# Optimization experiments

Measured on AMD Instinct MI355X. Metric: run time of the kernel, lower is better.

Reference implementation:

```python
"""Hybrid decoder layer with parallel head groups (Hymba-style integration).

One layer (DEPTH = 1) over the residual stream x: (BATCH, SEQ, D_MODEL) float32.
  h   = RMSNorm(x)
  P   = h @ w_in            single combined input projection, columns partitioned into
        [NSA q | NSA k/v for compressed, selected, window branches | NSA branch gates | gMLP u,v]
  A   = native sparse attention head group (16 query heads, 4 KV groups, ALiBi, QK-norm)
  Bm  = chunked gMLP spatial-gating head group (8 channel groups, causal 128x128 mixing per group)
  x   = x + concat(A, Bm) @ w_out
  x   = x + ConvFFN(RMSNorm(x))   gated MLP with causal depthwise conv (width 3) before the activation
Output: (BATCH, SEQ, D_MODEL).
"""
import numpy as np
import jax
import jax.numpy as jnp
from jax import lax

D_MODEL = 2048
BATCH = 4
SEQ = 4096
DEPTH = 1

D_MIX = D_MODEL
NSA_HEADS = 16
NSA_KV_GROUPS = 4
NSA_REP = NSA_HEADS // NSA_KV_GROUPS
HEAD_DIM = 64
NSA_WIDTH = NSA_HEADS * HEAD_DIM
GMLP_WIDTH = D_MIX - NSA_WIDTH
GMLP_GROUPS = 8
GMLP_GROUP_DIM = GMLP_WIDTH // GMLP_GROUPS
GMLP_CHUNK = 128
CMP_BLOCK = 32
CMP_STRIDE = 16
CMP_HIDDEN = 256
SEL_BLOCK = 64
SEL_TOPK = 16
WINDOW = 512
Q_BLOCK = 128
N_BRANCH = 3
Q_COLS = NSA_WIDTH
KV_COLS = NSA_KV_GROUPS * HEAD_DIM
GATE_COLS = NSA_HEADS * N_BRANCH
IN_COLS = Q_COLS + 6 * KV_COLS + GATE_COLS + 2 * GMLP_WIDTH
D_FF = 5632
CONV_WIDTH = 3
NORM_EPS = 1e-6
LN_EPS = 1e-5
NEG_BIG = -1e30
SEL_BIG = 1e9


def _rms_norm(x, w):
    xf = x.astype(jnp.float32)
    y = xf * lax.rsqrt(jnp.mean(xf * xf, axis=-1, keepdims=True) + NORM_EPS)
    return (y * w.astype(jnp.float32)).astype(x.dtype)


def _layer_norm(x, w, b):
    xf = x.astype(jnp.float32)
    mu = jnp.mean(xf, axis=-1, keepdims=True)
    var = jnp.mean(jnp.square(xf - mu), axis=-1, keepdims=True)
    y = (xf - mu) * lax.rsqrt(var + LN_EPS)
    return (y * w.astype(jnp.float32) + b.astype(jnp.float32)).astype(x.dtype)


def _masked_softmax(s, mask):
    s = jnp.where(mask, s, NEG_BIG)
    m = jnp.max(s, axis=-1, keepdims=True)
    e = jnp.where(mask, jnp.exp(s - m), 0.0)
    return e / jnp.maximum(jnp.sum(e, axis=-1, keepdims=True), 1e-30)


def _alibi_slopes(n):
    return np.power(2.0, -8.0 * np.arange(1, n + 1) / n).astype(np.float32)


def _cmp_sel_overlap(n_cmp, n_sel):
    start = np.arange(n_cmp)[:, None] * CMP_STRIDE
    s0 = np.arange(n_sel)[None, :] * SEL_BLOCK
    return ((start < s0 + SEL_BLOCK) & (start + CMP_BLOCK > s0)).astype(np.float32)


def _compress(raw, idx, pos, w1, w2):
    blk = raw[:, idx] + pos[None, None, :, None, :]
    b, n, l, g, d = blk.shape
    blk = blk.transpose(0, 3, 1, 2, 4).reshape(b, g, n, l * d)
    return jax.nn.gelu(blk @ w1) @ w2


def _nsa(q, kc_raw, vc_raw, ks, vs, kw, vw, gate_logits, q_norm_w, k_norm_w, cmp_pos, cmp_w1, cmp_w2):
    B, T, _ = q.shape
    G, R, Dh = NSA_KV_GROUPS, NSA_REP, HEAD_DIM
    n_cmp = (T - CMP_BLOCK) // CMP_STRIDE + 1
    n_sel = T // SEL_BLOCK
    k_sel = min(SEL_TOPK, n_sel)
    n_qb = T // Q_BLOCK

    q = _rms_norm(q.reshape(B, T, NSA_HEADS, Dh), q_norm_w) * (Dh ** -0.5)
    q = q.reshape(B, T, G, R, Dh).transpose(0, 2, 3, 1, 4)
    gates = jax.nn.sigmoid(gate_logits.astype(jnp.float32))
    gates = gates.reshape(B, T, G, R, N_BRANCH).transpose(0, 2, 3, 1, 4)

    def kv_heads(a):
        return a.reshape(B, T, G, Dh)

    idx_c = np.arange(n_cmp)[:, None] * CMP_STRIDE + np.arange(CMP_BLOCK)[None, :]
    kc = _rms_norm(_compress(kv_heads(kc_raw), idx_c, cmp_pos[0], cmp_w1[0], cmp_w2[0]), k_norm_w[0])
    vc = _compress(kv_heads(vc_raw), idx_c, cmp_pos[1], cmp_w1[1], cmp_w2[1])
    cmp_end = jnp.asarray(idx_c[:, -1].astype(np.int32))
    cmp_center = jnp.asarray(idx_c.mean(axis=1).astype(np.float32))
    overlap = jnp.asarray(_cmp_sel_overlap(n_cmp, n_sel))

    ks = _rms_norm(kv_heads(ks), k_norm_w[1]).transpose(0, 2, 1, 3).reshape(B, G, n_sel, SEL_BLOCK, Dh)
    vs = kv_heads(vs).transpose(0, 2, 1, 3).reshape(B, G, n_sel, SEL_BLOCK, Dh)

    pad = ((0, 0), (0, 0), (WINDOW, 0), (0, 0))
    kw = jnp.pad(_rms_norm(kv_heads(kw), k_norm_w[2]).transpose(0, 2, 1, 3), pad)
    vw = jnp.pad(kv_heads(vw).transpose(0, 2, 1, 3), pad)

    slopes = jnp.asarray(_alibi_slopes(NSA_HEADS).reshape(G, R))[None, :, :, None, None]
    b_idx = jnp.arange(B)[:, None, None, None]
    g_idx = jnp.arange(G)[None, :, None, None]
    sel_off = jnp.arange(SEL_BLOCK, dtype=jnp.int32)
    win_off = jnp.arange(WINDOW + Q_BLOCK, dtype=jnp.int32)
    blk_ids = jnp.arange(n_sel, dtype=jnp.int32)

    def attend_block(qb):
        q0 = qb * Q_BLOCK
        qblk = lax.dynamic_slice_in_dim(q, q0, Q_BLOCK, axis=3)
        gblk = lax.dynamic_slice_in_dim(gates, q0, Q_BLOCK, axis=3)
        t = q0 + jnp.arange(Q_BLOCK, dtype=jnp.int32)
        tf = t.astype(jnp.float32)

        s_c = jnp.einsum('bgrqd,bgnd->bgrqn', qblk, kc).astype(jnp.float32)
        s_c = s_c - slopes * (tf[:, None] - cmp_center[None, :])
        p_c = _masked_softmax(s_c, cmp_end[None, :] <= t[:, None])
        o_c = jnp.einsum('bgrqn,bgnd->bgrqd', p_c.astype(vc.dtype), vc)

        imp = jnp.einsum('bgrqn,nj->bgqj', p_c, overlap)
        cur = t[:, None] // SEL_BLOCK
        valid = blk_ids[None, :] <= cur
        forced = (blk_ids[None, :] == 0) | (blk_ids[None, :] == cur) | (blk_ids[None, :] == cur - 1)
        score = jnp.where(valid, jnp.where(forced, SEL_BIG, imp), -SEL_BIG)
        top_val, top_idx = lax.top_k(score, k_sel)
        kg = ks[b_idx, g_idx, top_idx]
        vg = vs[b_idx, g_idx, top_idx]
        pos = top_idx[..., None] * SEL_BLOCK + sel_off
        m_s = (top_val > -0.5 * SEL_BIG)[..., None] & (pos <= t[:, None, None])
        s_s = jnp.einsum('bgrqd,bgqkld->bgrqkl', qblk, kg).astype(jnp.float32)
        s_s = s_s - slopes[..., None] * (tf[:, None, None] - pos.astype(jnp.float32))[:, :, None]
        n_keys = k_sel * SEL_BLOCK
        p_s = _masked_softmax(s_s.reshape(B, G, R, Q_BLOCK, n_keys),
                              m_s.reshape(B, G, 1, Q_BLOCK, n_keys)).reshape(s_s.shape)
        o_s = jnp.einsum('bgrqkl,bgqkld->bgrqd', p_s.astype(vg.dtype), vg)

        kwb = lax.dynamic_slice_in_dim(kw, q0, WINDOW + Q_BLOCK, axis=2)
        vwb = lax.dynamic_slice_in_dim(vw, q0, WINDOW + Q_BLOCK, axis=2)
        posw = q0 - WINDOW + win_off
        dist = t[:, None] - posw[None, :]
        m_w = (posw[None, :] >= 0) & (dist >= 0) & (dist < WINDOW)
        s_w = jnp.einsum('bgrqd,bgkd->bgrqk', qblk, kwb).astype(jnp.float32)
        s_w = s_w - slopes * dist.astype(jnp.float32)
        p_w = _masked_softmax(s_w, m_w)
        o_w = jnp.einsum('bgrqk,bgkd->bgrqd', p_w.astype(vwb.dtype), vwb)

        o = gblk[..., 0:1] * o_c + gblk[..., 1:2] * o_s + gblk[..., 2:3] * o_w
        return o.astype(q.dtype)

    out = lax.map(attend_block, jnp.arange(n_qb, dtype=jnp.int32))
    return out.transpose(1, 0, 4, 2, 3, 5).reshape(B, T, NSA_WIDTH)


def _spatial_gating(z, ln_w, ln_b, sw, sb):
    B, T, _ = z.shape
    u, v = jnp.split(jax.nn.gelu(z), 2, axis=-1)
    v = _layer_norm(v, ln_w, ln_b)
    v = v.reshape(B, T // GMLP_CHUNK, GMLP_CHUNK, GMLP_GROUPS, GMLP_GROUP_DIM)
    causal = jnp.tril(jnp.ones((GMLP_CHUNK, GMLP_CHUNK), dtype=bool))
    w = jnp.where(causal[None], sw, jnp.zeros_like(sw))
    v_mix = jnp.einsum('gts,bnsgc->bntgc', w, v) + sb.T[None, None, :, :, None]
    return u * v_mix.reshape(B, T, GMLP_WIDTH)


def _conv_ffn(x, w_up, conv_w, conv_b, w_down):
    h = x @ w_up
    T = h.shape[1]
    hp = jnp.pad(h, ((0, 0), (CONV_WIDTH - 1, 0), (0, 0)))
    h = conv_b + sum(conv_w[k] * hp[:, k:k + T] for k in range(CONV_WIDTH))
    gate, up = jnp.split(h, 2, axis=-1)
    return (jax.nn.silu(gate) * up) @ w_down


def setup_inputs(seed: int = 0) -> dict:
    key = jax.random.key(seed)
    ks = jax.random.split(key, 18)
    f32 = jnp.float32
    nrm = lambda k, shape, s: jax.random.normal(k, shape, f32) * s
    return {
        "x": nrm(ks[0], (BATCH, SEQ, D_MODEL), 1.0),
        "attn_norm_w": 1.0 + nrm(ks[1], (D_MODEL,), 0.02),
        "w_in": nrm(ks[2], (D_MODEL, IN_COLS), D_MODEL ** -0.5),
        "q_norm_w": 1.0 + nrm(ks[3], (HEAD_DIM,), 0.02),
        "k_norm_w": 1.0 + nrm(ks[4], (N_BRANCH, HEAD_DIM), 0.02),
        "cmp_pos": nrm(ks[5], (2, CMP_BLOCK, HEAD_DIM), 0.1),
        "cmp_w1": nrm(ks[6], (2, CMP_BLOCK * HEAD_DIM, CMP_HIDDEN), (CMP_BLOCK * HEAD_DIM) ** -0.5),
        "cmp_w2": nrm(ks[7], (2, CMP_HIDDEN, HEAD_DIM), CMP_HIDDEN ** -0.5),
        "gmlp_ln_w": 1.0 + nrm(ks[8], (GMLP_WIDTH,), 0.02),
        "gmlp_ln_b": nrm(ks[9], (GMLP_WIDTH,), 0.02),
        "spatial_w": nrm(ks[10], (GMLP_GROUPS, GMLP_CHUNK, GMLP_CHUNK), 0.5 * GMLP_CHUNK ** -0.5),
        "spatial_b": 1.0 + nrm(ks[11], (GMLP_GROUPS, GMLP_CHUNK), 0.1),
        "w_out": nrm(ks[12], (D_MIX, D_MODEL), D_MIX ** -0.5),
        "ffn_norm_w": 1.0 + nrm(ks[13], (D_MODEL,), 0.02),
        "w_up": nrm(ks[14], (D_MODEL, 2 * D_FF), D_MODEL ** -0.5),
        "conv_w": nrm(ks[15], (CONV_WIDTH, 2 * D_FF), CONV_WIDTH ** -0.5),
        "conv_b": nrm(ks[16], (2 * D_FF,), 0.02),
        "w_down": nrm(ks[17], (D_FF, D_MODEL), D_FF ** -0.5),
    }


def reference(x, attn_norm_w, w_in, q_norm_w, k_norm_w, cmp_pos, cmp_w1, cmp_w2, gmlp_ln_w, gmlp_ln_b,
              spatial_w, spatial_b, w_out, ffn_norm_w, w_up, conv_w, conv_b, w_down):
    splits = [int(c) for c in np.cumsum([Q_COLS] + [KV_COLS] * 6 + [GATE_COLS])]
    for _ in range(DEPTH):
        h = _rms_norm(x, attn_norm_w)
        proj = h @ w_in
        q, kc, vc, ksl, vsl, kwn, vwn, gl, z = jnp.split(proj, splits, axis=-1)
        a = _nsa(q, kc, vc, ksl, vsl, kwn, vwn, gl, q_norm_w, k_norm_w, cmp_pos, cmp_w1, cmp_w2)
        b = _spatial_gating(z, gmlp_ln_w, gmlp_ln_b, spatial_w, spatial_b)
        x = x + jnp.concatenate([a, b], axis=-1) @ w_out
        x = x + _conv_ffn(_rms_norm(x, ffn_norm_w), w_up, conv_w, conv_b, w_down)
    return x
```

## Files before the change

kernel.hip:

```cpp
#include <hip/hip_runtime.h>
#include <cstdio>
#include <cstdint>

constexpr int D_MODEL = 2048, BATCH = 4, SEQ = 4096, MTOK = BATCH * SEQ;
constexpr int IN_COLS = 4656, NPROJ = 4864;
constexpr int D_FF = 5632, N_UP = 2 * D_FF;
constexpr int NBG = 16;
constexpr size_t KVSZ = (size_t)NBG * SEQ * 64;
constexpr float LOG2E = 1.4426950408889634f;

constexpr size_t MiB = 1u << 20;
constexpr size_t WS_CTL = 0;
constexpr size_t WS_WIN = 1 * MiB, WS_WOUT = 20 * MiB, WS_WUP = 28 * MiB, WS_WDOWN = 72 * MiB, WS_W1C = 94 * MiB;
constexpr size_t WS_SMALL = 96 * MiB;
constexpr size_t SM_BIASP = 0, SM_BIAS1 = 65536, SM_R2 = 131072, SM_W2T = 196608  , SM_SWB = 262144  ;
constexpr size_t WS_XN = 97 * MiB;
constexpr size_t WS_Q = 161 * MiB;
constexpr size_t WS_KV6 = 193 * MiB;
constexpr size_t WS_U = 241 * MiB, WS_GV = 273 * MiB;
constexpr size_t WS_GATES = 305 * MiB;
constexpr size_t WS_VSTAT = 308 * MiB;
constexpr size_t WS_KC = 310 * MiB, WS_VC = 310 * MiB + 524288;
constexpr size_t WS_HC = 311 * MiB;
constexpr size_t WS_AB = 315 * MiB;
// ... 97 lines not shown
#pragma unroll
                    for (int bj = 0; bj < 2; ++bj) {
                        const f32x4 v0 = acc[ai][bj][m][0] * r * wv[bj][0], v1 = acc[ai][bj][m][1] * r * wv[bj][1];
                        u32x4 o; o.x = cvt_pk_bf16(v0[0], v0[1]); o.y = cvt_pk_bf16(v0[2], v0[3]); o.z = cvt_pk_bf16(v1[0], v1[1]); o.w = cvt_pk_bf16(v1[2], v1[3]);
                        *(u32x4*)(dst + 32 * bj) = o;
                    }
                }
        } else if (pn < 18) {
            const bool isv = pn >= 14; const int ct = isv ? pn - 14 : pn - 10;
            bf16_t* base = (isv ? GV : U) + ct * 256 + wc * 64 + 8 * fq;
#pragma unroll
            for (int ai = 0; ai < 2; ++ai)
#pragma unroll
                for (int m = 0; m < 4; ++m) {
                    const int row = row0 + ai * HALF + m * 16; float s1 = 0.f, s2 = 0.f;
#pragma unroll
                    for (int bj = 0; bj < 2; ++bj) {
                        f32x4 v0 = acc[ai][bj][m][0], v1 = acc[ai][bj][m][1];
#pragma unroll
                        for (int e = 0; e < 4; ++e) { v0[e] = gelu_tanh(v0[e]); v1[e] = gelu_tanh(v1[e]); s1 += v0[e] + v1[e]; s2 += v0[e] * v0[e] + v1[e] * v1[e]; }
                        u32x4 o; o.x = cvt_pk_bf16(v0[0], v0[1]); o.y = cvt_pk_bf16(v0[2], v0[3]); o.z = cvt_pk_bf16(v1[0], v1[1]); o.w = cvt_pk_bf16(v1[2], v1[3]);
                        *(u32x4*)(base + (size_t)row * 1024 + 32 * bj) = o;
                    }
                    if (isv) {
                        s1 += __shfl_xor(s1, 16); s1 += __shfl_xor(s1, 32); s2 += __shfl_xor(s2, 16); s2 += __shfl_xor(s2, 32);
                        if (fq == 0) { float* p = VSTAT + ((size_t)row * 16 + ct * 4 + wc) * 2; p[0] = s1; p[1] = s2; }
                    }
                }
        } else {
            if (wc == 0) {
#pragma unroll
                for (int ai = 0; ai < 2; ++ai)
#pragma unroll
                    for (int m = 0; m < 4; ++m) {
                        const int row = row0 + ai * HALF + m * 16;
#pragma unroll
                        for (int bj = 0; bj < 2; ++bj)
#pragma unroll
                            for (int n = 0; n < 2; ++n) {
                                const int L = 32 * bj + 8 * fq + 4 * n;
                                if (L < 48) { f32x4 v = acc[ai][bj][m][n]; f32x4 o; o[0] = sigmoidf_(v[0]); o[1] = sigmoidf_(v[1]); o[2] = sigmoidf_(v[2]); o[3] = sigmoidf_(v[3]); *(f32x4*)(GATES + (size_t)row * 48 + L) = o; }
                            }
                    }
            }
        }
    }
};
struct EpiCmp {
    static constexpr bool PERM = true, AFTER_DRAIN = false;
    bf16_t* HC; const float* bias1;
    __device__ __forceinline__ void operator()(const f32x4 (&acc)[2][2][4][2], const Unit& u, int wr, int wc, int fr, int fq) const {
        const int row0 = u.pm * BM + wr * 64 + fr, col0 = wc * 32 + 8 * fq;
        f32x4 bv[2][2];
#pragma unroll
        for (int bj = 0; bj < 2; ++bj)
#pragma unroll
            for (int n = 0; n < 2; ++n) bv[bj][n] = *(const f32x4*)(bias1 + u.pn * 256 + col0 + bj * HALF + 4 * n);
#pragma unroll
        for (int ai = 0; ai < 2; ++ai)
#pragma unroll
            for (int m = 0; m < 4; ++m) { bf16_t* rowp = HC + (size_t)(row0 + ai * HALF + m * 16) * 256 + col0;
#pragma unroll
                for (int bj = 0; bj < 2; ++bj) { f32x4 v0 = acc[ai][bj][m][0] + bv[bj][0], v1 = acc[ai][bj][m][1] + bv[bj][1];
#pragma unroll
                    for (int e = 0; e < 4; ++e) { v0[e] = gelu_tanh(v0[e]); v1[e] = gelu_tanh(v1[e]); }
                    u32x4 o; o.x = cvt_pk_bf16(v0[0], v0[1]); o.y = cvt_pk_bf16(v0[2], v0[3]); o.z = cvt_pk_bf16(v1[0], v1[1]); o.w = cvt_pk_bf16(v1[2], v1[3]);
                    *(u32x4*)(rowp + bj * HALF) = o; } }
    }
};
struct CmpOrder {
    int c, G;
    __device__ bool next(int i, Unit& u) const { const int L = i * G + c; if (L >= 32) return false; u.pm = L; u.pn = L >> 4; return true; }
    __device__ __forceinline__ void a_ready(const Unit&) const {}
    __device__ __forceinline__ void done(const Unit&) const {}
};
struct EpiRes1 {
    static constexpr bool PERM = false, AFTER_DRAIN = false;
    const float* x; float* out; bf16_t* X1b; float* SSQ;
    __device__ __forceinline__ void operator()(const f32x4 (&acc)[2][2][4][2], const Unit& u, int wr, int wc, int fr, int fq) const {
        const int row0 = u.pm * BM + wr * 64 + fr, col0 = u.pn * BM + wc * 32 + 4 * fq;
#pragma unroll
        for (int ai = 0; ai < 2; ++ai)
#pragma unroll
            for (int m = 0; m < 4; ++m) { const int row = row0 + ai * HALF + m * 16; const size_t off = (size_t)row * D_MODEL + col0; float ss = 0.f;
#pragma unroll
                for (int bj = 0; bj < 2; ++bj)
#pragma unroll
                    for (int n = 0; n < 2; ++n) { const size_t o2 = off + bj * HALF + n * 16; const f32x4 v = *(const f32x4*)(x + o2) + acc[ai][bj][m][n];
                        ss += (v[0] * v[0] + v[1] * v[1]) + (v[2] * v[2] + v[3] * v[3]);
                        u32x2_t w; w.x = cvt_pk_bf16(v[0], v[1]); w.y = cvt_pk_bf16(v[2], v[3]); *(u32x2_t*)(X1b + o2) = w; }
                ss += __shfl_xor(ss, 16); ss += __shfl_xor(ss, 32);
                if (fq == 0) SSQ[(size_t)row * 32 + u.pn * 4 + wc] = ss; }
    }
};
struct EpiUpV1 {
    static constexpr bool PERM = true, AFTER_DRAIN = false;
    bf16_t* HID; const float* R2;
    __device__ __forceinline__ void operator()(const f32x4 (&acc)[2][2][4][2], const Unit& u, int wr, int wc, int fr, int fq) const {
        const int row0 = u.pm * BM + wr * 64 + fr, col0 = u.pn * BM + wc * 32 + 8 * fq;
#pragma unroll
        for (int ai = 0; ai < 2; ++ai)
#pragma unroll
            for (int m = 0; m < 4; ++m) { const int row = row0 + ai * HALF + m * 16; const float r = R2[row]; bf16_t* rowp = HID + (size_t)row * N_UP + col0;
#pragma unroll
                for (int bj = 0; bj < 2; ++bj) { const f32x4 v0 = acc[ai][bj][m][0] * r, v1 = acc[ai][bj][m][1] * r;
                    u32x4 o; o.x = cvt_pk_bf16(v0[0], v0[1]); o.y = cvt_pk_bf16(v0[2], v0[3]); o.z = cvt_pk_bf16(v1[0], v1[1]); o.w = cvt_pk_bf16(v1[2], v1[3]);
                    *(u32x4*)(rowp + bj * HALF) = o; } }
    }
};
struct EpiDown {
    static constexpr bool PERM = false, AFTER_DRAIN = false;
    float* out; const bf16_t* X1b;
    __device__ __forceinline__ void operator()(const f32x4 (&acc)[2][2][4][2], const Unit& u, int wr, int wc, int fr, int fq) const {
        const int row0 = u.pm * BM + wr * 64 + fr, col0 = u.pn * BM + wc * 32 + 4 * fq;
#pragma unroll
        for (int ai = 0; ai < 2; ++ai)
#pragma unroll
            for (int m = 0; m < 4; ++m) { const size_t off = (size_t)(row0 + ai * HALF + m * 16) * D_MODEL + col0;
#pragma unroll
                for (int bj = 0; bj < 2; ++bj)
#pragma unroll
                    for (int n = 0; n < 2; ++n) { const u32x2_t w = *(const u32x2_t*)(X1b + off + bj * HALF + n * 16);
                        f32x4 v; v[0] = __uint_as_float(w.x << 16); v[1] = __uint_as_float(w.x & 0xffff0000u); v[2] = __uint_as_float(w.y << 16); v[3] = __uint_as_float(w.y & 0xffff0000u);
                        *(f32x4*)(out + off + bj * HALF + n * 16) = v + acc[ai][bj][m][n]; } }
    }
};
__device__ __forceinline__ unsigned f2bf_(float f) { unsigned u = __float_as_uint(f); return (u + 0x7fffu + ((u >> 16) & 1u)) >> 16; }
struct EpiUpConv {
    static constexpr bool PERM = true, AFTER_DRAIN = false;
    bf16_t* G; const float* R2; const float* cw; const float* cb; float* HLAST; float* FIRST; PG8_LAS unsigned char* xlds;
    __device__ __forceinline__ void operator()(const f32x4 (&acc)[2][2][4][2], const Unit& u, int wr, int wc, int fr_in, int fq_in) const {
        (void)fr_in; (void)fq_in;
        unsigned z_ = 0u; asm volatile("" : "+v"(z_));
        const int lane_ = (int)__builtin_amdgcn_mbcnt_hi(~0u, __builtin_amdgcn_mbcnt_lo(~0u, z_)); const int fr = lane_ & 15, fq = lane_ >> 4;
        const int row0 = u.pm * BM + wr * 64 + fr;
        PG8_LAS float* X = (PG8_LAS float*)xlds;
        const unsigned tile = (unsigned)(u.pm * (N_UP / 256) + u.pn);
        if (fr >= 14) {
#pragma unroll
            for (int ai = 0; ai < 2; ++ai) { const int sg = 2 * ai + wr; const float r3 = R2[row0 + ai * HALF + 48];
#pragma unroll
                for (int bj = 0; bj < 2; ++bj)
#pragma unroll
                    for (int n = 0; n < 2; ++n) { const f32x4 h = acc[ai][bj][3][n] * r3;
                        *(PG8_LAS f32x4*)(X + ((sg * 4 + wc) * 2 + (fr - 14)) * 64 + bj * 32 + 8 * fq + 4 * n) = h;
                        if (ai == 1 && wr == 1) *(f32x4*)(HLAST + (unsigned)((tile * 2 + (fr - 14)) * 256 + bj * HALF + wc * 32 + 8 * fq + 4 * n)) = h; } }
        }
        PG8_LAS float* R2L = X + 3072;
        PG8_LAS float* Wl = X + 2048;
        { const int t_ = (wr * 4 + wc) * 64 + fq * 16 + fr;
#pragma unroll
          for (int i2 = 0; i2 < 2; ++i2) { const int i = t_ + 512 * i2, k = i >> 8, p = i & 255, c = (p < 128 ? 0 : D_FF - 128) + u.pn * 128 + p;
              Wl[i] = k < 3 ? cw[(unsigned)(k * N_UP + c)] : cb[(unsigned)c]; }
          if (t_ < 256) R2L[t_] = R2[u.pm * BM + t_]; }
        asm volatile("s_waitcnt vmcnt(0) lgkmcnt(0)" ::: "memory"); __builtin_amdgcn_s_barrier(); asm volatile("" ::: "memory");
        const int cbase = u.pn * 128 + wc * 32 + 8 * fq;
        const bool seq_start = (u.pm & 15) == 0;
#pragma unroll
        for (int ai = 0; ai < 2; ++ai) {
            const int sg = 2 * ai + wr;
            float rs[4];
#pragma unroll
            for (int m = 0; m < 4; ++m) rs[m] = R2L[wr * 64 + fr + ai * HALF + m * 16];
            const bool defer = (ai == 0) && (wr == 0) && !seq_start && (fr < 2);
#pragma unroll
            for (int n = 0; n < 2; ++n) {
                unsigned pk[4][2];
#pragma unroll
                for (int e = 0; e < 4; ++e) {
                    asm volatile("" ::: "memory"); __builtin_amdgcn_sched_barrier(0);
                    PG8_LAS const float* wp = Wl + wc * 32 + 8 * fq + 4 * n + e;
                    const float wg0 = wp[0], wg1 = wp[256], wg2 = wp[512], bg = wp[768], wu0 = wp[128], wu1 = wp[384], wu2 = wp[640], bu = wp[896];
                    float hg1 = 0.f, hg2 = 0.f, hu1 = 0.f, hu2 = 0.f;
                    if (ai == 1 || wr == 1) { PG8_LAS const float* xp = X + (((sg - 1) * 4 + wc) * 2) * 64 + 8 * fq + 4 * n + e; hg2 = xp[0]; hg1 = xp[64]; hu2 = xp[32]; hu1 = xp[96]; }
                    float ag = hg1, bgp = fr == 0 ? hg2 : hg1, au = hu1, bup = fr == 0 ? hu2 : hu1;
#pragma unroll
                    for (int m = 0; m < 4; ++m) {
                        const float vg = acc[ai][0][m][n][e] * rs[m], vu = acc[ai][1][m][n][e] * rs[m];
                        const float rg1 = __uint_as_float(__builtin_amdgcn_update_dpp(0u, __float_as_uint(vg), 0x121, 0xf, 0xf, false)), rg2 = __uint_as_float(__builtin_amdgcn_update_dpp(0u, __float_as_uint(vg), 0x122, 0xf, 0xf, false));
                        const float ru1 = __uint_as_float(__builtin_amdgcn_update_dpp(0u, __float_as_uint(vu), 0x121, 0xf, 0xf, false)), ru2 = __uint_as_float(__builtin_amdgcn_update_dpp(0u, __float_as_uint(vu), 0x122, 0xf, 0xf, false));
                        const float pg1 = fr >= 1 ? rg1 : ag, pg2 = fr >= 2 ? rg2 : bgp, pu1 = fr >= 1 ? ru1 : au, pu2 = fr >= 2 ? ru2 : bup;
                        const float cg = bg + wg0 * pg2 + wg1 * pg1 + wg2 * vg, cu = bu + wu0 * pu2 + wu1 * pu1 + wu2 * vu;
                        if (m == 0 && defer) { float* fp = FIRST + (unsigned)((tile * 2 + fr) * 256 + wc * 32 + 8 * fq + 4 * n + e); fp[0] = cg; fp[HALF] = cu; }
                        const unsigned hb = cvt_pk_bf16(cg * sigmoidf_(cg) * cu, 0.f);
                        if ((e & 1) == 0) pk[m][e >> 1] = hb; else pk[m][e >> 1] |= hb << 16;
                        ag = rg1; bgp = rg2; au = ru1; bup = ru2;
                    }
                }
#pragma unroll
                for (int m = 0; m < 4; ++m)
                    if (!(m == 0 && defer)) { u32x2_t o; o.x = pk[m][0]; o.y = pk[m][1]; *(u32x2_t*)(G + (unsigned)((row0 + ai * HALF + m * 16) * D_FF + cbase + 4 * n)) = o; }
            }
        }
    }
};
template <class Epi, class Sched, bool ALIGN_EPI = false, bool SP2 = false>
__device__ __forceinline__ void gemm_phase(PG8_LAS unsigned char* lds, const Gemm g, const Sched& S, const Epi& E, const int wave_s) {
    const int tid = fresh_tid(wave_s), wid = wave_s, lane = tid & 63,
          wr = wid >> 2, wc = wid & 3, fr = lane & 15, fq = lane >> 4;
    const int K = g.K, nt = K / BK;
    unsigned voffA[2], voffB[2];
#pragma unroll
    for (int i = 0; i < 2; ++i) { int R, C; stage_rc(tid * 16 + i * 8192, R, C); const int Rb = Epi::PERM ? ((R & ~31) + perm32(R & 31)) : R;
        voffA[i] = (unsigned)(R * g.lda + C) * 2u; voffB[i] = (unsigned)(Rb * K + C) * 2u; }
    const size_t kstep = (size_t)(BK * 2);
    const size_t hstepA = (size_t)HALF * g.lda * 2, hstepB = (size_t)HALF * K * 2;
    const size_t tstepA = 2 * hstepA, tstepB = 2 * hstepB;
// ... 193 lines not shown
        for (int k = 0; k < 64; ++k) { const f32x4_t w = ((const f32x4_t*)(w1 + (size_t)k * 256))[lane]; a += w * pp[k]; }
        ((f32x4_t*)(BIASP + (size_t)it * 256))[lane] = a;
    }
}

__device__ __forceinline__ void bias1_stage(unsigned char* ws, int idx  ) {
    const float* BIASP = (const float*)(ws + WS_SMALL + SM_BIASP); float* BIAS1 = (float*)(ws + WS_SMALL + SM_BIAS1);
    const int kv = idx >> 8, j = idx & 255; float s = 0.f;
    for (int kc = 0; kc < 32; ++kc) s += BIASP[(size_t)(kv * 32 + kc) * 256 + j];
    BIAS1[idx] = s;
}
__device__ __forceinline__ void cmp2_row(const Ptrs& P, int R, int lane) {
    unsigned char* ws = P.ws; const bf16_t* HC = (const bf16_t*)(ws + WS_HC);
    const int kv = R >> 12, rr = R & 4095, n = rr & 255;
    bf16_t* dst = (bf16_t*)(ws + (kv ? WS_VC : WS_KC)) + (size_t)rr * 64 + lane;
    if (n == 255) { *dst = 0; return; }
    const float* w2 = P.in[7] + (size_t)kv * 256 * 64;
    const u32x2_t hr = *(const u32x2_t*)(HC + (size_t)R * 256 + 4 * lane);
    float h[4] = {__uint_as_float(hr.x << 16), __uint_as_float(hr.x & 0xffff0000u), __uint_as_float(hr.y << 16), __uint_as_float(hr.y & 0xffff0000u)};
    float o = 0.f;
    for (int jj = 0; jj < 64; ++jj) {
#pragma unroll
        for (int i = 0; i < 4; ++i) o += __shfl(h[i], jj) * w2[(size_t)(4 * jj + i) * 64 + lane];
    }
    if (kv == 0) { const float ss = wave_sum(o * o); o *= __builtin_amdgcn_rsqf(ss * (1.0f / 64.0f) + 1e-6f) * P.in[4][lane]; }
    *dst = (bf16_t)f2bf(o);
}

__device__ __forceinline__ void gmlp_unit_v1(const Ptrs& P, LAS unsigned char* lds, int unit, const int wave_s) {
    unsigned char* ws = P.ws; const int tid = fresh_tid(wave_s);
    const int g = unit & 7, chunk = (unit >> 3) & 31, b = unit >> 8; const int m0 = b * SEQ + chunk * 128;
    LAS float* vn = (LAS float*)lds; LAS float* Wl = (LAS float*)(lds + 65536); LAS float* st = (LAS float*)(lds + 131072);
    const bf16_t* GV = (const bf16_t*)(ws + WS_GV); const bf16_t* U = (const bf16_t*)(ws + WS_U); const float* VSTAT = (const float*)(ws + WS_VSTAT);
    bf16_t* AB = (bf16_t*)(ws + WS_AB);
    const float* ln_w = P.in[8]; const float* ln_b = P.in[9]; const float* sw = P.in[10]; const float* sb = P.in[11];
    if (tid < 128) { const float* p = VSTAT + (size_t)(m0 + tid) * 32; float s1 = 0.f, s2 = 0.f;
#pragma unroll
        for (int i = 0; i < 16; ++i) { s1 += p[2 * i]; s2 += p[2 * i + 1]; }
        const float mean = s1 * (1.0f / 1024.0f); float var = s2 * (1.0f / 1024.0f) - mean * mean; var = var < 0.f ? 0.f : var;
        st[2 * tid] = mean; st[2 * tid + 1] = __builtin_amdgcn_rsqf(var + 1e-5f); }
    for (int i = 0; i < 32; ++i) { const int idx = tid + 512 * i, t = idx >> 7, s = idx & 127; Wl[idx] = (s <= t) ? sw[(size_t)g * 16384 + idx] : 0.f; }
    __syncthreads();
#pragma unroll
    for (int i = 0; i < 4; ++i) { const int idx = tid + 512 * i, s = idx >> 4, c8 = idx & 15;
        const u32x4_t raw = *(const u32x4_t*)(GV + (size_t)(m0 + s) * 1024 + g * 128 + 8 * c8); float f[8]; unpack8(raw, f);
        const float mean = st[2 * s], rstd = st[2 * s + 1];
#pragma unroll
        for (int e = 0; e < 8; ++e) { const int c = g * 128 + 8 * c8 + e; vn[s * 128 + 8 * c8 + e] = (f[e] - mean) * rstd * ln_w[c] + ln_b[c]; } }
    __syncthreads();
    const int c = tid & 127, tq = tid >> 7;
    for (int i = 0; i < 8; ++i) {
        const int t0 = 4 * (tq + 4 * i); float a0 = 0.f, a1 = 0.f, a2 = 0.f, a3 = 0.f;
        for (int s4 = 0; s4 <= t0; s4 += 4) {
            const f32x4_t w0 = *(const LAS f32x4_t*)(Wl + (t0 + 0) * 128 + s4), w1 = *(const LAS f32x4_t*)(Wl + (t0 + 1) * 128 + s4), w2 = *(const LAS f32x4_t*)(Wl + (t0 + 2) * 128 + s4), w3 = *(const LAS f32x4_t*)(Wl + (t0 + 3) * 128 + s4);
#pragma unroll
            for (int k = 0; k < 4; ++k) { const float v = vn[(s4 + k) * 128 + c]; a0 += w0[k] * v; a1 += w1[k] * v; a2 += w2[k] * v; a3 += w3[k] * v; }
        }
        const float av[4] = {a0, a1, a2, a3};
#pragma unroll
        for (int k = 0; k < 4; ++k) { const int t = t0 + k; const size_t row = (size_t)(m0 + t);
            const float uu = bf2f(U[row * 1024 + g * 128 + c]); AB[row * 2048 + 1024 + g * 128 + c] = (bf16_t)f2bf(uu * (av[k] + sb[g * 128 + t])); }
    }
    __syncthreads();
}

__device__ __forceinline__ void conv_item(const Ptrs& P, int b, int idx) {
    const int t = idx / 704, c8 = idx % 704, c0 = 8 * c8, j = c0 >> 7, i0 = c0 & 127;
    const bf16_t* HID = (const bf16_t*)(P.ws + WS_HID); const float* cw = P.in[15]; const float* cb = P.in[16];
    float gt[8], up[8];
#pragma unroll
    for (int e = 0; e < 8; ++e) { gt[e] = cb[c0 + e]; up[e] = cb[D_FF + c0 + e]; }
#pragma unroll
    for (int k = 0; k < 3; ++k) { const int tt = t - 2 + k; if (tt < 0) continue;
        float hg[8], hu[8]; unpack8(*(const u32x4_t*)(HID + (size_t)tt * N_UP + 256 * j + i0), hg); unpack8(*(const u32x4_t*)(HID + (size_t)tt * N_UP + 256 * j + 128 + i0), hu);
#pragma unroll
        for (int e = 0; e < 8; ++e) { gt[e] += cw[(size_t)k * N_UP + c0 + e] * hg[e]; up[e] += cw[(size_t)k * N_UP + D_FF + c0 + e] * hu[e]; } }
    float r[8];
#pragma unroll
    for (int e = 0; e < 8; ++e) r[e] = gt[e] * sigmoidf_(gt[e]) * up[e];
    u32x4_t o; o.x = pk2(r[0], r[1]); o.y = pk2(r[2], r[3]); o.z = pk2(r[4], r[5]); o.w = pk2(r[6], r[7]);
    *(u32x4_t*)((bf16_t*)(P.ws + WS_G) + ((size_t)b * SEQ + t) * D_FF + c0) = o;
}

constexpr int LW_OUT = 32 * 64, LW_UP = 32 * 352, LW_DOWN = 88 * 64, LW_ITEMS = LW_OUT + LW_UP + LW_DOWN, LW_CHUNKS = LW_ITEMS / 64;
static_assert(LW_ITEMS % 64 == 0, "late weight items per chunk");
__device__ __forceinline__ void late_weight_chunk(const Ptrs& P, LAS unsigned char* lds, int chunk, const int wave) {
    const int lane = fresh_lane();
    LAS float* scr = (LAS float*)(lds + wave * 16384);
    unsigned char* ws = P.ws;
    for (int i = 0; i < 8; ++i) {
        int r = chunk * 64 + i * 8 + wave;
        if (r < LW_OUT) { transpose_item(P.in[12], 2048, 2048, (bf16_t*)(ws + WS_WOUT), nullptr, RmIdent(), scr, r, lane); continue; } r -= LW_OUT;
        if (r < LW_UP) { transpose_item(P.in[14], 2048, N_UP, (bf16_t*)(ws + WS_WUP), P.in[13], RmWup(), scr, r, lane); continue; } r -= LW_UP;
        transpose_item(P.in[17], D_FF, 2048, (bf16_t*)(ws + WS_WDOWN), nullptr, RmIdent(), scr, r, lane);
    }
}

namespace nsa {
using bf16x8 = __attribute__((ext_vector_type(8))) short;
using s16x4 = __attribute__((ext_vector_type(4))) short;
using f32x16 = __attribute__((ext_vector_type(16))) float;
typedef float f32x2_t __attribute__((ext_vector_type(2))); typedef __bf16 bf16x2_t __attribute__((ext_vector_type(2)));
constexpr int L_K = 0, L_V = 16384, L_WSF = 32768, L_OST = 34816, L_IMP = 100352, L_MASK = 116736, L_WU = 117248, L_END = 117312;
constexpr int SLOTB = 8192;
constexpr float THR = 8.0f;
#define NSA_SBAR() __builtin_amdgcn_sched_barrier(0)
__device__ __forceinline__ int crow(int r, int hi) { return (r & 3) + 8 * (r >> 2) + 4 * hi; }
__device__ __forceinline__ void glds16(const void* gbase  , unsigned voff  , unsigned lds_dst) { unsigned keep;
    asm volatile("s_mov_b32 %0, m0\n\ts_mov_b32 m0, %3\n\ts_nop 0\n\tglobal_load_lds_dwordx4 %1, %2\n\ts_mov_b32 m0, %0" : "=&s"(keep) : "v"(voff), "s"(gbase), "s"(lds_dst) : "memory"); }
__device__ __forceinline__ unsigned cvtpk_s(float lo, float hi) { f32x2_t v = {lo, hi}; bf16x2_t b = __builtin_convertvector(v, bf16x2_t); return __builtin_bit_cast(unsigned, b); }
#define NSA_WAIT_BAR() asm volatile("s_waitcnt vmcnt(0) lgkmcnt(0)\n\ts_barrier" ::: "memory")

__device__ __forceinline__ void qkt(f32x16& p0, f32x16& p1, LAS const char* Kslot, const bf16x8 (&qr)[4], int r32, int hi) {
    LAS const char* kb = Kslot + hi * 1024 + r32 * 16;
#pragma unroll
    for (int d0 = 0; d0 < 4; ++d0) {
        const bf16x8 b0 = *(LAS const bf16x8*)(kb + d0 * 2048);
        const bf16x8 b1 = *(LAS const bf16x8*)(kb + d0 * 2048 + 512);
        p0 = __builtin_amdgcn_mfma_f32_32x32x16_bf16(b0, qr[d0], p0, 0, 0, 0); p1 = __builtin_amdgcn_mfma_f32_32x32x16_bf16(b1, qr[d0], p1, 0, 0, 0);
    }
}
struct VFrag { s16x4 lo[2][4], hi[2][4]; };
__device__ __forceinline__ void vload(VFrag& f, int vb) {
#pragma unroll
    for (int d0 = 0; d0 < 2; ++d0)
#pragma unroll
        for (int ks = 0; ks < 4; ++ks) {
            asm volatile("ds_read_b64_tr_b16 %0,%1 offset:%c2" : "=&v"(f.lo[d0][ks]) : "v"(vb), "i"(d0 * 4096 + ks * 1024) : "memory");
            asm volatile("ds_read_b64_tr_b16 %0,%1 offset:%c2" : "=&v"(f.hi[d0][ks]) : "v"(vb), "i"(d0 * 4096 + ks * 1024 + 512) : "memory"); }
}
__device__ __forceinline__ void pvmma(f32x16 (&o)[2], VFrag& f, bf16x8 pa0, bf16x8 pa1, bf16x8 pa2, bf16x8 pa3) {
    asm volatile("s_waitcnt lgkmcnt(0)" : "+v"(f.lo[0][0]), "+v"(f.lo[0][1]), "+v"(f.lo[0][2]), "+v"(f.lo[0][3]), "+v"(f.hi[0][0]), "+v"(f.hi[0][1]), "+v"(f.hi[0][2]), "+v"(f.hi[0][3]) :: "memory");
    asm volatile("" : "+v"(f.lo[1][0]), "+v"(f.lo[1][1]), "+v"(f.lo[1][2]), "+v"(f.lo[1][3]), "+v"(f.hi[1][0]), "+v"(f.hi[1][1]), "+v"(f.hi[1][2]), "+v"(f.hi[1][3]));
    NSA_SBAR();
#pragma unroll
    for (int d0 = 0; d0 < 2; ++d0) {
#define NSA_PK(k) (bf16x8){f.lo[d0][k][0], f.lo[d0][k][1], f.lo[d0][k][2], f.lo[d0][k][3], f.hi[d0][k][0], f.hi[d0][k][1], f.hi[d0][k][2], f.hi[d0][k][3]}
        o[d0] = __builtin_amdgcn_mfma_f32_32x32x16_bf16(pa0, NSA_PK(0), o[d0], 0, 0, 0);
        o[d0] = __builtin_amdgcn_mfma_f32_32x32x16_bf16(pa1, NSA_PK(1), o[d0], 0, 0, 0);
        o[d0] = __builtin_amdgcn_mfma_f32_32x32x16_bf16(pa2, NSA_PK(2), o[d0], 0, 0, 0);
        o[d0] = __builtin_amdgcn_mfma_f32_32x32x16_bf16(pa3, NSA_PK(3), o[d0], 0, 0, 0);
#undef NSA_PK
    }
}
__device__ __forceinline__ void pv(f32x16 (&o)[2], int vb, bf16x8 pa0, bf16x8 pa1, bf16x8 pa2, bf16x8 pa3) { VFrag f; vload(f, vb); pvmma(o, f, pa0, pa1, pa2, pa3); }
__device__ __forceinline__ float rowmax32(const f32x16& p0, const f32x16& p1) {
    float a = __builtin_fmaxf(p0[0], p1[0]);
#pragma unroll
    for (int r = 1; r < 16; ++r) a = __builtin_fmaxf(a, __builtin_fmaxf(p0[r], p1[r]));
    auto rr = __builtin_amdgcn_permlane32_swap(__float_as_uint(a), __float_as_uint(a), false, false);
    return __builtin_fmaxf(__uint_as_float(rr[0]), __uint_as_float(rr[1]));
}
struct State { float m, l; f32x16 o[2]; };
__device__ __forceinline__ void state_init(State& s) { s.m = -1e30f; s.l = 0.f; s.o[0] = f32x16{}; s.o[1] = f32x16{}; }

template <int BMUL, int MASK, bool LOADV>
__device__ __forceinline__ void tile_scores(f32x16& p0, f32x16& p1, LAS const char* Kslot, const bf16x8 (&qr)[4], const f32x16& bk, float c0, float b32, int lim, int r32, int hi, VFrag& vf, int vb) {
#pragma unroll
    for (int r = 0; r < 16; ++r) { const float b = (BMUL == 1) ? bk[r] + c0 : __builtin_fmaf(bk[r], (float)BMUL, c0); p0[r] = b; p1[r] = b + b32; }
    qkt(p0, p1, Kslot, qr, r32, hi);
    if (LOADV) vload(vf, vb);
    const int limh = lim - 4 * hi;
#pragma unroll
    for (int r = 0; r < 16; ++r) {
        const int kk = (r & 3) + 8 * (r >> 2);
        if (MASK == 1) { if (!(kk <= limh)) p0[r] = -INFINITY; if (!(kk + 32 <= limh)) p1[r] = -INFINITY; }
        if (MASK == 2) { if (!(kk > limh)) p0[r] = -INFINITY; if (!(kk + 32 > limh)) p1[r] = -INFINITY; }
        if (MASK == 3) { if (!(kk < limh)) p0[r] = -INFINITY; if (!(kk + 32 < limh)) p1[r] = -INFINITY; }
    }
}
__device__ __forceinline__ float tile_ref(const State& st, float rb0, bool rowlive) { return (st.m < -1e29f && rowlive) ? rb0 : st.m; }
__device__ __forceinline__ void tile_softmax_pv(State& st, f32x16& p0, f32x16& p1, float mref, VFrag& vf, LAS float* wsf, int r32, int hi) {
    float a0 = p0[0], a1 = p1[0];
#pragma unroll
    for (int r = 1; r < 16; ++r) { a0 = __builtin_fmaxf(a0, p0[r]); a1 = __builtin_fmaxf(a1, p1[r]); }
    float mx = __builtin_fmaxf(a0, a1);
    { auto rr = __builtin_amdgcn_permlane32_swap(__float_as_uint(mx), __float_as_uint(mx), false, false); mx = __builtin_fmaxf(__uint_as_float(rr[0]), __uint_as_float(rr[1])); }
    if (__any(mx > THR)) {
// ... 548 lines not shown
```

Baseline: 1.777 ms.

## Batch epilogue residual loads and software-pipeline late weight transpose

The residual epilogues now issue all global loads of x / X1b for a group of rows before computing, with scheduling barriers so the loads overlap instead of serializing per row. The late weight transpose is rewritten as a double-buffered load/store pipeline over 32-item chunks, reordering work so w_up is transposed first, then w_down, then w_out. This is meant to hide global-load latency in the weight preprocessing and epilogues. In exchange it raises register pressure (64 floats of buffers per lane) and changes chunk count and ordering, which interacts with whatever schedules the late chunks.

```diff
diff --git a/kernel.hip b/kernel.hip
--- a/kernel.hip
+++ b/kernel.hip
@@ -203,15 +203,27 @@
 #pragma unroll
         for (int ai = 0; ai < 2; ++ai)
 #pragma unroll
-            for (int m = 0; m < 4; ++m) { const int row = row0 + ai * HALF + m * 16; const size_t off = (size_t)row * D_MODEL + col0; float ss = 0.f;
-#pragma unroll
-                for (int bj = 0; bj < 2; ++bj)
-#pragma unroll
-                    for (int n = 0; n < 2; ++n) { const size_t o2 = off + bj * HALF + n * 16; const f32x4 v = *(const f32x4*)(x + o2) + acc[ai][bj][m][n];
-                        ss += (v[0] * v[0] + v[1] * v[1]) + (v[2] * v[2] + v[3] * v[3]);
-                        u32x2_t w; w.x = cvt_pk_bf16(v[0], v[1]); w.y = cvt_pk_bf16(v[2], v[3]); *(u32x2_t*)(X1b + o2) = w; }
-                ss += __shfl_xor(ss, 16); ss += __shfl_xor(ss, 32);
-                if (fq == 0) SSQ[(size_t)row * 32 + u.pn * 4 + wc] = ss; }
+            for (int mp = 0; mp < 2; ++mp) {
+                f32x4 xin[2][2][2];
+#pragma unroll
+                for (int mi = 0; mi < 2; ++mi)
+#pragma unroll
+                    for (int bj = 0; bj < 2; ++bj)
+#pragma unroll
+                        for (int n = 0; n < 2; ++n) xin[mi][bj][n] = *(const f32x4*)(x + (size_t)(row0 + ai * HALF + (2 * mp + mi) * 16) * D_MODEL + col0 + bj * HALF + n * 16);
+                __builtin_amdgcn_sched_barrier(0);
+#pragma unroll
+                for (int mi = 0; mi < 2; ++mi) { const int m = 2 * mp + mi, row = row0 + ai * HALF + m * 16; const size_t off = (size_t)row * D_MODEL + col0; float ss = 0.f;
+#pragma unroll
+                    for (int bj = 0; bj < 2; ++bj)
+#pragma unroll
+                        for (int n = 0; n < 2; ++n) { const f32x4 v = xin[mi][bj][n] + acc[ai][bj][m][n];
+                            ss += (v[0] * v[0] + v[1] * v[1]) + (v[2] * v[2] + v[3] * v[3]);
+                            u32x2_t w; w.x = cvt_pk_bf16(v[0], v[1]); w.y = cvt_pk_bf16(v[2], v[3]); *(u32x2_t*)(X1b + off + bj * HALF + n * 16) = w; }
+                    ss += __shfl_xor(ss, 16); ss += __shfl_xor(ss, 32);
+                    if (fq == 0) SSQ[(size_t)row * 32 + u.pn * 4 + wc] = ss; }
+                __builtin_amdgcn_sched_barrier(0);
+            }
     }
 };
 struct EpiUpV1 {
@@ -235,15 +247,25 @@
     __device__ __forceinline__ void operator()(const f32x4 (&acc)[2][2][4][2], const Unit& u, int wr, int wc, int fr, int fq) const {
         const int row0 = u.pm * BM + wr * 64 + fr, col0 = u.pn * BM + wc * 32 + 4 * fq;
 #pragma unroll
-        for (int ai = 0; ai < 2; ++ai)
+        for (int ai = 0; ai < 2; ++ai) {
+            u32x2_t xin[4][2][2];
+#pragma unroll
+            for (int m = 0; m < 4; ++m)
+#pragma unroll
+                for (int bj = 0; bj < 2; ++bj)
+#pragma unroll
+                    for (int n = 0; n < 2; ++n) xin[m][bj][n] = *(const u32x2_t*)(X1b + (size_t)(row0 + ai * HALF + m * 16) * D_MODEL + col0 + bj * HALF + n * 16);
+            __builtin_amdgcn_sched_barrier(0);
 #pragma unroll
             for (int m = 0; m < 4; ++m) { const size_t off = (size_t)(row0 + ai * HALF + m * 16) * D_MODEL + col0;
 #pragma unroll
                 for (int bj = 0; bj < 2; ++bj)
 #pragma unroll
-                    for (int n = 0; n < 2; ++n) { const u32x2_t w = *(const u32x2_t*)(X1b + off + bj * HALF + n * 16);
+                    for (int n = 0; n < 2; ++n) { const u32x2_t w = xin[m][bj][n];
                         f32x4 v; v[0] = __uint_as_float(w.x << 16); v[1] = __uint_as_float(w.x & 0xffff0000u); v[2] = __uint_as_float(w.y << 16); v[3] = __uint_as_float(w.y & 0xffff0000u);
                         *(f32x4*)(out + off + bj * HALF + n * 16) = v + acc[ai][bj][m][n]; } }
+            __builtin_amdgcn_sched_barrier(0);
+        }
     }
 };
 __device__ __forceinline__ unsigned f2bf_(float f) { unsigned u = __float_as_uint(f); return (u + 0x7fffu + ((u >> 16) & 1u)) >> 16; }
@@ -603,18 +625,45 @@
     *(u32x4_t*)((bf16_t*)(P.ws + WS_G) + ((size_t)b * SEQ + t) * D_FF + c0) = o;
 }
 
-constexpr int LW_OUT = 32 * 64, LW_UP = 32 * 352, LW_DOWN = 88 * 64, LW_ITEMS = LW_OUT + LW_UP + LW_DOWN, LW_CHUNKS = LW_ITEMS / 64;
-static_assert(LW_ITEMS % 64 == 0, "late weight items per chunk");
+constexpr int LW_CH = 32;
+constexpr int LW_OUT = 32 * 64, LW_UP = 32 * 352, LW_DOWN = 88 * 64, LW_C_OUT = LW_OUT / LW_CH, LW_C_UP = LW_UP / LW_CH, LW_C_DOWN = LW_DOWN / LW_CH, LW_CHUNKS = LW_C_OUT + LW_C_UP + LW_C_DOWN;
+static_assert(LW_OUT % LW_CH == 0 && LW_UP % LW_CH == 0 && LW_DOWN % LW_CH == 0, "late weight items per chunk");
+template <class RowMap>
+__device__ __forceinline__ void lw_load(float (&v)[32], const float* __restrict__ W, int N, int item, int lane) {
+    const int nblk = N / 32, kb = item / nblk, nb = item % nblk;
+    const float* p = W + (size_t)(64 * kb + (lane >> 5)) * N + 32 * nb + (lane & 31);
+#pragma unroll
+    for (int i = 0; i < 32; ++i) v[i] = p[(size_t)(2 * i) * N];
+}
+template <class RowMap>
+__device__ __forceinline__ void lw_store(const float (&v)[32], int K, int N, bf16_t* WT, const float* __restrict__ kscale, RowMap rm, LAS float* scr, int item, int lane) {
+    const int nblk = N / 32, kb = item / nblk, nb = item % nblk, k0 = 64 * kb, n0 = 32 * nb;
+#pragma unroll
+    for (int i = 0; i < 32; ++i) { const int kk = 2 * i + (lane >> 5); scr[kk * 33 + (lane & 31)] = kscale ? v[i] * kscale[k0 + kk] : v[i]; }
+    asm volatile("s_waitcnt lgkmcnt(0)" ::: "memory");
+    const int c = lane & 7;
+#pragma unroll
+    for (int j = 0; j < 4; ++j) { const int nl = (lane >> 3) + 8 * j; const LAS float* s = scr + (8 * c) * 33 + nl;
+        u32x4_t o; o.x = pk2(s[0 * 33], s[1 * 33]); o.y = pk2(s[2 * 33], s[3 * 33]); o.z = pk2(s[4 * 33], s[5 * 33]); o.w = pk2(s[6 * 33], s[7 * 33]);
+        *(u32x4_t*)(WT + (size_t)rm(n0 + nl) * K + k0 + 8 * c) = o; }
+    asm volatile("s_waitcnt lgkmcnt(0)" ::: "memory");
+}
+template <class RowMap>
+__device__ __forceinline__ void lw_run(const float* __restrict__ W, int K, int N, bf16_t* WT, const float* __restrict__ kscale, RowMap rm, LAS float* scr, int item0, int wave, int lane) {
+    float va[32], vb[32];
+    lw_load<RowMap>(va, W, N, item0 + wave, lane);
+    lw_load<RowMap>(vb, W, N, item0 + wave + 8, lane);  lw_store(va, K, N, WT, kscale, rm, scr, item0 + wave, lane);
+    lw_load<RowMap>(va, W, N, item0 + wave + 16, lane); lw_store(vb, K, N, WT, kscale, rm, scr, item0 + wave + 8, lane);
+    lw_load<RowMap>(vb, W, N, item0 + wave + 24, lane); lw_store(va, K, N, WT, kscale, rm, scr, item0 + wave + 16, lane);
+    lw_store(vb, K, N, WT, kscale, rm, scr, item0 + wave + 24, lane);
+}
 __device__ __forceinline__ void late_weight_chunk(const Ptrs& P, LAS unsigned char* lds, int chunk, const int wave) {
     const int lane = fresh_lane();
     LAS float* scr = (LAS float*)(lds + wave * 16384);
     unsigned char* ws = P.ws;
-    for (int i = 0; i < 8; ++i) {
-        int r = chunk * 64 + i * 8 + wave;
-        if (r < LW_OUT) { transpose_item(P.in[12], 2048, 2048, (bf16_t*)(ws + WS_WOUT), nullptr, RmIdent(), scr, r, lane); continue; } r -= LW_OUT;
-        if (r < LW_UP) { transpose_item(P.in[14], 2048, N_UP, (bf16_t*)(ws + WS_WUP), P.in[13], RmWup(), scr, r, lane); continue; } r -= LW_UP;
-        transpose_item(P.in[17], D_FF, 2048, (bf16_t*)(ws + WS_WDOWN), nullptr, RmIdent(), scr, r, lane);
-    }
+    if (chunk < LW_C_UP) lw_run(P.in[14], 2048, N_UP, (bf16_t*)(ws + WS_WUP), P.in[13], RmWup(), scr, chunk * LW_CH, wave, lane);
+    else if (chunk < LW_C_UP + LW_C_DOWN) lw_run(P.in[17], D_FF, 2048, (bf16_t*)(ws + WS_WDOWN), nullptr, RmIdent(), scr, (chunk - LW_C_UP) * LW_CH, wave, lane);
+    else lw_run(P.in[12], 2048, 2048, (bf16_t*)(ws + WS_WOUT), nullptr, RmIdent(), scr, (chunk - LW_C_UP - LW_C_DOWN) * LW_CH, wave, lane);
 }
 
 namespace nsa {
```

After: 1.740 ms. 1.02x faster.
